# Optimization experiments

Measured on AMD Instinct MI355X. Metric: run time of the kernel, lower is better.

## Reference

```python
"""Hybrid bidirectional encoder block (Griffin/Hawk-style parallel gated merge).

One trunk layer:
  u   = RMSNorm(h)
  z   = u @ W_in            single combined projection, columns partitioned into
                            [B_a | C_a | V_a | Q | K | V | gate_a | gate_b]
  y_a = W_out_a( B_a * dwconv3_centred( C_a * V_a ) )            short gated conv mixer
  y_b = W_o( windowed GQA(rope(Q), rope(K), V), +-128 tokens, per-head sink )
  h   = h + W_mix( sigmoid(gate_a) * y_a + sigmoid(gate_b) * y_b )
  h   = h + W_down( silu(a) * b ),  [a|b] = dwconv3_centred(RMSNorm(h) @ W_up) + bias
Final RMSNorm.

Inputs: x (BATCH, SEQ, D_MODEL) float32 plus per-layer parameters stacked on a
leading DEPTH axis. Output: (BATCH, SEQ, D_MODEL).
"""
import jax, jax.numpy as jnp
from jax import lax
import numpy as np

D_MODEL = 2048
BATCH = 1
SEQ = 16384
DEPTH = 1

D_CONV = D_MODEL // 2
CONV_WIDTH = 3
N_HEADS = 16
N_KV_HEADS = 4
HEAD_DIM = 64
D_ATTN = N_HEADS * HEAD_DIM
D_KV = N_KV_HEADS * HEAD_DIM
WINDOW = 128
BLOCK = 128
ROPE_THETA = 10000.0
N_BRANCH = 2
D_FF = 5632
EPS = 1e-6

SPLIT_SIZES = (D_CONV, D_CONV, D_CONV, D_ATTN, D_KV, D_KV, D_MODEL, D_MODEL)
SPLIT_POINTS = tuple(int(p) for p in np.cumsum(SPLIT_SIZES)[:-1])
D_IN_PROJ = int(sum(SPLIT_SIZES))


def rmsnorm(x, g):
    xf = x.astype(jnp.float32)
    y = xf * lax.rsqrt(jnp.mean(xf * xf, axis=-1, keepdims=True) + EPS)
    return (y * g.astype(jnp.float32)).astype(x.dtype)


def centred_dwconv3(x, w):
    xp = jnp.pad(x, ((0, 0), (1, 1), (0, 0)))
    return xp[:, :-2] * w[0] + xp[:, 1:-1] * w[1] + xp[:, 2:] * w[2]


def rope(x, seq_len):
    half = HEAD_DIM // 2
    inv_freq = ROPE_THETA ** (-jnp.arange(0, half, dtype=jnp.float32) / half)
    ang = jnp.arange(seq_len, dtype=jnp.float32)[:, None] * inv_freq[None, :]
    cos = jnp.cos(ang)[None, :, None, :]
    sin = jnp.sin(ang)[None, :, None, :]
    xf = x.astype(jnp.float32)
    x1, x2 = xf[..., :half], xf[..., half:]
    out = jnp.concatenate([x1 * cos - x2 * sin, x2 * cos + x1 * sin], axis=-1)
    return out.astype(x.dtype)


def banded_window_attention(q, k, v, sink):
    b, s = q.shape[0], q.shape[1]
    nb = s // BLOCK
    grp = N_HEADS // N_KV_HEADS
    qb = q.reshape(b, nb, BLOCK, N_KV_HEADS, grp, HEAD_DIM)
    pad = ((0, 0), (BLOCK, BLOCK), (0, 0), (0, 0))
    kp = jnp.pad(k, pad).reshape(b, nb + 2, BLOCK, N_KV_HEADS, HEAD_DIM)
    vp = jnp.pad(v, pad).reshape(b, nb + 2, BLOCK, N_KV_HEADS, HEAD_DIM)
    kb = jnp.concatenate([kp[:, :-2], kp[:, 1:-1], kp[:, 2:]], axis=2)
    vb = jnp.concatenate([vp[:, :-2], vp[:, 1:-1], vp[:, 2:]], axis=2)
    scale = HEAD_DIM ** -0.5
    scores = jnp.einsum('bnqkgd,bnskd->bnkgqs', qb, kb).astype(jnp.float32) * scale
    blk = jnp.arange(nb)[:, None, None]
    qpos = blk * BLOCK + jnp.arange(BLOCK)[None, :, None]
    kpos = (blk - 1) * BLOCK + jnp.arange(3 * BLOCK)[None, None, :]
    mask = (jnp.abs(kpos - qpos) <= WINDOW) & (kpos >= 0) & (kpos < s)
    scores = jnp.where(mask[None, :, None, None], scores, -jnp.inf)
    sk = sink.astype(jnp.float32).reshape(1, 1, N_KV_HEADS, grp, 1)
    m = jnp.maximum(jnp.max(scores, axis=-1), sk)
    p = jnp.exp(scores - m[..., None])
    denom = jnp.sum(p, axis=-1) + jnp.exp(sk - m)
    p = (p / denom[..., None]).astype(v.dtype)
    out = jnp.einsum('bnkgqs,bnskd->bnqkgd', p, vb)
    return out.reshape(b, s, N_HEADS, HEAD_DIM)


def setup_inputs(seed: int = 0) -> dict:
    key = jax.random.key(seed)
    ks = jax.random.split(key, 16)
    f32 = jnp.float32

    def nrm(k, shape, fan_in):
        return jax.random.normal(k, shape, f32) * (fan_in ** -0.5)

    x = jax.random.normal(ks[0], (BATCH, SEQ, D_MODEL), f32)
    return {
        "x": x,
        "norm_mix_g": 1.0 + 0.02 * jax.random.normal(ks[1], (DEPTH, D_MODEL), f32),
        "w_in": nrm(ks[2], (DEPTH, D_MODEL, D_IN_PROJ), D_MODEL),
        "b_gate": 0.02 * jax.random.normal(ks[3], (DEPTH, N_BRANCH * D_MODEL), f32),
        "conv_a_w": nrm(ks[4], (DEPTH, CONV_WIDTH, D_CONV), CONV_WIDTH),
        "w_out_a": nrm(ks[5], (DEPTH, D_CONV, D_MODEL), D_CONV),
        "sink_logits": 0.5 * jax.random.normal(ks[6], (DEPTH, N_HEADS), f32),
        "w_o_attn": nrm(ks[7], (DEPTH, D_ATTN, D_MODEL), D_ATTN),
        "w_mix_out": nrm(ks[8], (DEPTH, D_MODEL, D_MODEL), D_MODEL),
        "norm_ffn_g": 1.0 + 0.02 * jax.random.normal(ks[9], (DEPTH, D_MODEL), f32),
        "ffn_w_up": nrm(ks[10], (DEPTH, D_MODEL, 2 * D_FF), D_MODEL),
        "ffn_conv_w": nrm(ks[11], (DEPTH, CONV_WIDTH, 2 * D_FF), CONV_WIDTH),
        "ffn_conv_b": 0.02 * jax.random.normal(ks[12], (DEPTH, 2 * D_FF), f32),
        "ffn_w_down": nrm(ks[13], (DEPTH, D_FF, D_MODEL), D_FF),
        "norm_final_g": 1.0 + 0.02 * jax.random.normal(ks[14], (D_MODEL,), f32),
    }


def reference(x, norm_mix_g, w_in, b_gate, conv_a_w, w_out_a, sink_logits, w_o_attn,
              w_mix_out, norm_ffn_g, ffn_w_up, ffn_conv_w, ffn_conv_b, ffn_w_down,
              norm_final_g):
    b, s, _ = x.shape
    h = x
    for l in range(DEPTH):
        u = rmsnorm(h, norm_mix_g[l])
        z = u @ w_in[l]
        b_a, c_a, v_a, q, k, v, gl_a, gl_b = jnp.split(z, SPLIT_POINTS, axis=-1)
        y_a = (b_a * centred_dwconv3(c_a * v_a, conv_a_w[l])) @ w_out_a[l]
        q = rope(q.reshape(b, s, N_HEADS, HEAD_DIM), s)
        k = rope(k.reshape(b, s, N_KV_HEADS, HEAD_DIM), s)
        v = v.reshape(b, s, N_KV_HEADS, HEAD_DIM)
        att = banded_window_attention(q, k, v, sink_logits[l])
        y_b = att.reshape(b, s, D_ATTN) @ w_o_attn[l]
        g_a = jax.nn.sigmoid(gl_a + b_gate[l, :D_MODEL])
        g_b = jax.nn.sigmoid(gl_b + b_gate[l, D_MODEL:])
        h = h + (g_a * y_a + g_b * y_b) @ w_mix_out[l]
        u2 = rmsnorm(h, norm_ffn_g[l])
        up = centred_dwconv3(u2 @ ffn_w_up[l], ffn_conv_w[l]) + ffn_conv_b[l]
        a, gv = up[..., :D_FF], up[..., D_FF:]
        h = h + (jax.nn.silu(a) * gv) @ ffn_w_down[l]
    return rmsnorm(h, norm_final_g)
```

## Files before the change

kernel.hip:

```cpp
#include <hip/hip_runtime.h>
#include <hip/hip_cooperative_groups.h>
#include <cstdio>
#include <cstdint>
namespace cg = cooperative_groups;
#ifndef MK_N_LAUNCHES
#define MK_N_LAUNCHES 1
#endif

namespace pg8 {
#define PG8_LAS __attribute__((address_space(3)))
typedef unsigned short bf16_t;
typedef short bf16x8 __attribute__((ext_vector_type(8)));
typedef float f32x4 __attribute__((ext_vector_type(4)));
typedef unsigned u32x4 __attribute__((ext_vector_type(4)));
constexpr int BM = 256, BK = 64, HALF = 128, HTB = HALF * BK * 2  , STAGE_BYTES = 8 * HTB, NXCD = 8, WGM = 8;

__host__ __device__ __forceinline__ int lds_byte(int r, int c) { const int st = (r >> 4) * 2 + (c >> 5), rr = r & 15, cc = c & 31, ob = rr * 64 + cc * 2; return st * 1024 + (ob ^ (((ob >> 9) & 1) << 5)); }
__host__ __device__ __forceinline__ void stage_rc(int b, int& R, int& C) { const int st = b / 1024, sb = b % 1024, swz = sb ^ (((sb >> 9) & 1) << 5); R = (st >> 1) * 16 + swz / 64; C = (st & 1) * 32 + (swz % 64) / 2; }
__host__ __device__ __forceinline__ int perm32(int rho) { const int n = rho >> 4, i = rho & 15; return 8 * (i >> 2) + 4 * n + (i & 3); }

struct Unit { int pm, pn; };
struct Gemm { const bf16_t* A; const bf16_t* Bt; int M, N, K; };

struct StaticOrder {
// ... 206 lines not shown
                const f32x4 r0 = *(const f32x4*)(rstd1 + tok0), r1 = *(const f32x4*)(rstd1 + tok0 + 4);
#pragma unroll
                for (int ai = 0; ai < 2; ++ai)
#pragma unroll
                    for (int m = 0; m < 4; ++m) {
                        const int d = ai * 128 + wr * 64 + m * 16 + fr;
                        const f32x4 v0 = acc[ai][bj][m][0] * r0, v1 = acc[ai][bj][m][1] * r1;
                        u32x4 w; w.x = cvt_pk_bf16(v0[0], v0[1]); w.y = cvt_pk_bf16(v0[2], v0[3]); w.z = cvt_pk_bf16(v1[0], v1[1]); w.w = cvt_pk_bf16(v1[2], v1[3]);
                        *(u32x4*)(vT + (size_t)d * SEQ + tok0) = w;
                    }
            }
            return;
        }
        const int kind = u.pn < 12 ? 0 : (u.pn < 17 ? 1 : 2);
#pragma unroll
        for (int ai = 0; ai < 2; ++ai)
#pragma unroll
            for (int m = 0; m < 4; ++m) {
                const int row = u.pm * 256 + ai * 128 + wr * 64 + m * 16 + fr;
                const float rs = rstd1[row];
                bf16_t* zr = z + (size_t)row * DIN;
#pragma unroll
                for (int bj = 0; bj < 2; ++bj) {
                    const int col0 = u.pn * 256 + bj * 128 + wc * 32 + 8 * fq;
                    f32x4 v0 = acc[ai][bj][m][0] * rs, v1 = acc[ai][bj][m][1] * rs;
                    if (kind == 1) {
                        const int hb = col0 & ~63, G4 = ((col0 & 63) >> 3) * 4;
                        const f32x4 cs = *(const f32x4*)(cosT + (size_t)row * 32 + G4), sn = *(const f32x4*)(sinT + (size_t)row * 32 + G4);
                        f32x4 o0 = v0 * cs - v1 * sn, o1 = v1 * cs + v0 * sn;
                        if (u.pn < 16) { o0 = o0 * QSCALE; o1 = o1 * QSCALE; }
                        u32x2 w0, w1; w0.x = cvt_pk_bf16(o0[0], o0[1]); w0.y = cvt_pk_bf16(o0[2], o0[3]); w1.x = cvt_pk_bf16(o1[0], o1[1]); w1.y = cvt_pk_bf16(o1[2], o1[3]);
                        *(u32x2*)(zr + hb + G4) = w0; *(u32x2*)(zr + hb + 32 + G4) = w1;
                    } else {
                        if (kind == 2) {
                            const f32x4 b0 = *(const f32x4*)(bgate + (col0 - C_GA)), b1 = *(const f32x4*)(bgate + (col0 - C_GA) + 4);
                            v0 = v0 + b0; v1 = v1 + b1;
#pragma unroll
                            for (int j = 0; j < 4; ++j) { v0[j] = sigmoidf_(v0[j]); v1[j] = sigmoidf_(v1[j]); }
                        }
                        u32x4 w; w.x = cvt_pk_bf16(v0[0], v0[1]); w.y = cvt_pk_bf16(v0[2], v0[3]); w.z = cvt_pk_bf16(v1[0], v1[1]); w.w = cvt_pk_bf16(v1[2], v1[3]);
                        *(u32x4*)(zr + col0) = w;
                    }
                }
            }
    }
};
struct Epi3 {
    static constexpr bool PERM = true, PERMA = false, AFTER_DRAIN = false;
    const bf16_t* z; bf16_t* P; bf16_t* mb;
    __device__ __forceinline__ void operator()(const f32x4 (&acc)[2][2][4][2], const Unit& u, int wr, int wc, int fr, int fq) const {
        const bool second = u.pm >= 64; const int pm = u.pm & 63, pn = u.pn & 7;
#pragma unroll
        for (int ai = 0; ai < 2; ++ai)
#pragma unroll
            for (int m = 0; m < 4; ++m) {
                const int row = pm * 256 + ai * 128 + wr * 64 + m * 16 + fr;
#pragma unroll
                for (int bj = 0; bj < 2; ++bj) {
                    const int col0 = pn * 256 + bj * 128 + wc * 32 + 8 * fq;
                    float g[8]; unpack8(*(const u32x4*)(z + (size_t)row * DIN + (second ? C_GB : C_GA) + col0), g);
                    float v[8];
#pragma unroll
                    for (int j = 0; j < 4; ++j) { v[j] = acc[ai][bj][m][0][j] * g[j]; v[4 + j] = acc[ai][bj][m][1][j] * g[4 + j]; }
                    if (second) {
                        float p[8]; unpack8(*(const u32x4*)(P + (size_t)row * DM + col0), p);
#pragma unroll
                        for (int j = 0; j < 8; ++j) v[j] += p[j];
                        *(u32x4*)(mb + (size_t)row * DM + col0) = pack8(v);
                    } else {
                        *(u32x4*)(P + (size_t)row * DM + col0) = pack8(v);
                    }
                }
            }
    }
};
struct EpiRes {
    static constexpr bool PERM = true, PERMA = false, AFTER_DRAIN = false;
    const float* hin; float* hout; bf16_t* hb; float* ssq;
    __device__ __forceinline__ void operator()(const f32x4 (&acc)[2][2][4][2], const Unit& u, int wr, int wc, int fr, int fq) const {
#pragma unroll
        for (int ai = 0; ai < 2; ++ai)
#pragma unroll
            for (int m = 0; m < 4; ++m) {
                const int row = u.pm * 256 + ai * 128 + wr * 64 + m * 16 + fr;
                float ss = 0.f;
#pragma unroll
                for (int bj = 0; bj < 2; ++bj) {
                    const int col0 = u.pn * 256 + bj * 128 + wc * 32 + 8 * fq;
                    const size_t off = (size_t)row * DM + col0;
                    const f32x4 h0 = *(const f32x4*)(hin + off) + acc[ai][bj][m][0], h1 = *(const f32x4*)(hin + off + 4) + acc[ai][bj][m][1];
                    *(f32x4*)(hout + off) = h0; *(f32x4*)(hout + off + 4) = h1;
                    ss += (h0[0] * h0[0] + h0[1] * h0[1]) + (h0[2] * h0[2] + h0[3] * h0[3]) + (h1[0] * h1[0] + h1[1] * h1[1]) + (h1[2] * h1[2] + h1[3] * h1[3]);
                    if (hb) { u32x4 w; w.x = cvt_pk_bf16(h0[0], h0[1]); w.y = cvt_pk_bf16(h0[2], h0[3]); w.z = cvt_pk_bf16(h1[0], h1[1]); w.w = cvt_pk_bf16(h1[2], h1[3]); *(u32x4*)(hb + off) = w; }
                }
                ss += __shfl_xor(ss, 16); ss += __shfl_xor(ss, 32);
                if (fq == 0) unsafeAtomicAdd(ssq + row, ss);
            }
    }
};
struct Epi5F {
    static constexpr bool PERM = true, PERMA = true, AFTER_DRAIN = false;
    bf16_t* act; bf16_t* edge; const float* ssq2; const float* cw; const float* cb;
    __device__ __forceinline__ void operator()(const f32x4 (&acc)[2][2][4][2], const Unit& u, int wr, int wc, int fr, int fq) const {
        const int ch0 = u.pn * 128 + wc * 32 + 8 * fq;
#pragma unroll
        for (int ai = 0; ai < 2; ++ai) {
            const int rbase = u.pm * 256 + ai * 128 + wr * 64, slab = rbase >> 6;
            const f32x4 sq = *(const f32x4*)(ssq2 + rbase + 4 * fr);
            float rs[4];
#pragma unroll
            for (int m = 0; m < 4; ++m) rs[m] = 1.0f / sqrtf(sq[m] * (1.0f / DM) + EPS);
            f32x4 V[2][4][2];
#pragma unroll
            for (int bj = 0; bj < 2; ++bj)
#pragma unroll
                for (int m = 0; m < 4; ++m)
#pragma unroll
                    for (int n = 0; n < 2; ++n) V[bj][m][n] = acc[ai][bj][m][n] * rs[m];
            if (fr == 0 || fr == 15) {
                const int e0 = fr == 0 ? 0 : 2;
#pragma unroll
                for (int e = 0; e < 2; ++e)
#pragma unroll
                    for (int bj = 0; bj < 2; ++bj) {
                        const f32x4 v0 = fr == 0 ? V[bj][e][0] : V[bj][2 + e][0], v1 = fr == 0 ? V[bj][e][1] : V[bj][2 + e][1];
                        u32x4 w; w.x = cvt_pk_bf16(v0[0], v0[1]); w.y = cvt_pk_bf16(v0[2], v0[3]); w.z = cvt_pk_bf16(v1[0], v1[1]); w.w = cvt_pk_bf16(v1[2], v1[3]);
                        *(u32x4*)(edge + ((size_t)((slab * 4 + e0 + e) * 2 + bj)) * DFF + ch0) = w;
                    }
            }
            u32x2 PK[4][2];
#pragma unroll
            for (int n = 0; n < 2; ++n) {
                f32x4 O[2][4];
#pragma unroll
                for (int bj = 0; bj < 2; ++bj) {
                    f32x4 pv, nx;
#pragma unroll
                    for (int j = 0; j < 4; ++j) { pv[j] = __shfl_up(V[bj][3][n][j], 1, 16); nx[j] = __shfl_down(V[bj][0][n][j], 1, 16); }
                    const int pc = bj * DFF + ch0 + 4 * n;
                    const f32x4 w0 = *(const f32x4*)(cw + pc), w1 = *(const f32x4*)(cw + 2 * DFF + pc), w2 = *(const f32x4*)(cw + 4 * DFF + pc), bb = *(const f32x4*)(cb + pc);
                    O[bj][0] = w0 * pv + w1 * V[bj][0][n] + w2 * V[bj][1][n] + bb;
                    O[bj][1] = w0 * V[bj][0][n] + w1 * V[bj][1][n] + w2 * V[bj][2][n] + bb;
                    O[bj][2] = w0 * V[bj][1][n] + w1 * V[bj][2][n] + w2 * V[bj][3][n] + bb;
                    O[bj][3] = w0 * V[bj][2][n] + w1 * V[bj][3][n] + w2 * nx + bb;
                }
#pragma unroll
                for (int m = 0; m < 4; ++m) {
                    float r[4];
#pragma unroll
                    for (int j = 0; j < 4; ++j) { const float A = O[0][m][j]; r[j] = A * sigmoidf_(A) * O[1][m][j]; }
                    PK[m][n].x = cvt_pk_bf16(r[0], r[1]); PK[m][n].y = cvt_pk_bf16(r[2], r[3]);
                }
            }
#pragma unroll
            for (int m = 0; m < 4; ++m) {
                u32x4 w; w.x = PK[m][0].x; w.y = PK[m][0].y; w.z = PK[m][1].x; w.w = PK[m][1].y;
                *(u32x4*)(act + (size_t)(rbase + 4 * fr + m) * DFF + ch0) = w;
            }
        }
    }
};

enum { RM_ID = 0, RM_WIN = 1, RM_UP = 2 };
template <int RM> __device__ __forceinline__ int rowmap(int n) {
    if (RM == RM_WIN) { if (n >= C_Q && n < C_V) { const int base = n & ~63, d = n & 63; return base + 8 * ((d & 31) >> 2) + 4 * (d >> 5) + (d & 3); } return n; }
    if (RM == RM_UP) { const int isgv = n >= DFF ? 1 : 0; const int cc = n - DFF * isgv; return 256 * (cc >> 7) + 128 * isgv + (cc & 127); }
    return n;
}
template <int RM> __device__ __forceinline__ void p0_transpose_item(const float* W, const float* gk, int K, int N, bf16_t* WT, int row_off, LAS float* scr, int item, int lane) {
    const int nblk = N / 64, kb = item / nblk, nb = item - kb * nblk, k0 = 64 * kb, n0 = 64 * nb;
    const int r = lane >> 4, n4 = (lane & 15) * 4;
    f32x4 v[16];
#pragma unroll
    for (int i = 0; i < 16; ++i) v[i] = *(const f32x4*)(W + (size_t)(k0 + 4 * i + r) * N + n0 + n4);
#pragma unroll
    for (int i = 0; i < 16; ++i) {
        const int kk = 4 * i + r; f32x4 w = v[i]; if (gk) w = w * gk[k0 + kk];
        LAS float* d = scr + kk * 65 + n4; d[0] = w[0]; d[1] = w[1]; d[2] = w[2]; d[3] = w[3];
    }
    asm volatile("s_waitcnt lgkmcnt(0)" ::: "memory");
    const int c = lane & 7;
#pragma unroll
    for (int j = 0; j < 8; ++j) { const int n = (lane >> 3) + 8 * j; const LAS float* s = scr + (8 * c) * 65 + n;
        u32x4 o; o.x = cvt_pk_bf16(s[0 * 65], s[1 * 65]); o.y = cvt_pk_bf16(s[2 * 65], s[3 * 65]); o.z = cvt_pk_bf16(s[4 * 65], s[5 * 65]); o.w = cvt_pk_bf16(s[6 * 65], s[7 * 65]);
        *(u32x4*)(WT + (size_t)(row_off + rowmap<RM>(n0 + n)) * K + k0 + 8 * c) = o; }
    asm volatile("s_waitcnt lgkmcnt(0)" ::: "memory");
}

struct Args { const float* in[15]; float* out; unsigned char* ws; int ph_lo, ph_hi; };

__device__ __forceinline__ void phase_prologue(const Args& a, LAS unsigned char* lds, int tid, int lane, int wave, int vcu, int G) {
    unsigned char* ws = a.ws;
    LAS float* scr = (LAS float*)(lds + wave * 16640);
    const int gw = vcu * NWAVES + wave, NGW = G * NWAVES;
    constexpr int I_IN = (DM / 64) * (DIN / 64), I_OA = (DCONV / 64) * (DM / 64), I_OB = (DATT / 64) * (DM / 64), I_MIX = (DM / 64) * (DM / 64), I_UP = (DM / 64) * (2 * DFF / 64), I_DN = (DFF / 64) * (DM / 64);
    constexpr int NITEMS = I_IN + I_OA + I_OB + I_MIX + I_UP + I_DN;
    for (int it = gw; it < NITEMS; it += NGW) {
        int r = it;
        if (r < I_IN) { p0_transpose_item<RM_WIN>(a.in[2], a.in[1], DM, DIN, (bf16_t*)(ws + WS_WIN), 0, scr, r, lane); continue; } r -= I_IN;
        if (r < I_OA) { p0_transpose_item<RM_ID>(a.in[5], nullptr, DCONV, DM, (bf16_t*)(ws + WS_BT3), 0, scr, r, lane); continue; } r -= I_OA;
        if (r < I_OB) { p0_transpose_item<RM_ID>(a.in[7], nullptr, DATT, DM, (bf16_t*)(ws + WS_BT3), DM, scr, r, lane); continue; } r -= I_OB;
        if (r < I_MIX) { p0_transpose_item<RM_ID>(a.in[8], nullptr, DM, DM, (bf16_t*)(ws + WS_WMIX), 0, scr, r, lane); continue; } r -= I_MIX;
        if (r < I_UP) { p0_transpose_item<RM_UP>(a.in[10], a.in[9], DM, 2 * DFF, (bf16_t*)(ws + WS_WUP), 0, scr, r, lane); continue; } r -= I_UP;
        p0_transpose_item<RM_ID>(a.in[13], nullptr, DFF, DM, (bf16_t*)(ws + WS_WDOWN), 0, scr, r, lane);
    }
    const float* x = a.in[0]; bf16_t* xb = (bf16_t*)(ws + WS_XB); float* rstd1 = (float*)(ws + WS_RSTD1);
    for (int m = gw; m < SEQ; m += NGW) {
        const f32x4* xr = (const f32x4*)(x + (size_t)m * DM) + lane; f32x4 v[8]; float s = 0.f;
#pragma unroll
        for (int j = 0; j < 8; ++j) { v[j] = xr[64 * j]; s += (v[j][0] * v[j][0] + v[j][1] * v[j][1]) + (v[j][2] * v[j][2] + v[j][3] * v[j][3]); }
        s = wave_sum(s);
        u32x2* o8 = (u32x2*)(xb + (size_t)m * DM) + lane;
#pragma unroll
        for (int j = 0; j < 8; ++j) { u32x2 w; w.x = cvt_pk_bf16(v[j][0], v[j][1]); w.y = cvt_pk_bf16(v[j][2], v[j][3]); o8[64 * j] = w; }
        if (lane == 0) rstd1[m] = 1.0f / sqrtf(s * (1.0f / DM) + EPS);
    }
    const int gt = vcu * NTHREADS + tid, NGT = G * NTHREADS;
    float* cosT = (float*)(ws + WS_COS); float* sinT = (float*)(ws + WS_SIN);
    for (int idx = gt; idx < SEQ * 32; idx += NGT) {
        const int t = idx >> 5, i = idx & 31;
        double f = 1.0; for (int k = 0; k < i; ++k) f *= 0.7498942093324559;
        const float inv = (float)f; const float angf = (float)t * inv;
        const double ang = (double)angf;
        const double kq = __builtin_rint(ang * 0.6366197723675814);
        double y = __builtin_fma(-kq, 1.5707963267948966, ang); y = __builtin_fma(-kq, 6.123233995736766e-17, y);
        const double y2 = y * y;
        double sp = -1.0 / 1307674368000.0; sp = sp * y2 + 1.0 / 6227020800.0; sp = sp * y2 - 1.0 / 39916800.0; sp = sp * y2 + 1.0 / 362880.0; sp = sp * y2 - 1.0 / 5040.0; sp = sp * y2 + 1.0 / 120.0; sp = sp * y2 - 1.0 / 6.0; sp = sp * y2 + 1.0; sp = sp * y;
        double cp = 1.0 / 20922789888000.0; cp = cp * y2 - 1.0 / 87178291200.0; cp = cp * y2 + 1.0 / 479001600.0; cp = cp * y2 - 1.0 / 3628800.0; cp = cp * y2 + 1.0 / 40320.0; cp = cp * y2 - 1.0 / 720.0; cp = cp * y2 + 1.0 / 24.0; cp = cp * y2 - 0.5; cp = cp * y2 + 1.0;
        const int q = ((int)kq) & 3;
        const double sv = (q == 0) ? sp : (q == 1) ? cp : (q == 2) ? -sp : -cp;
        const double cv = (q == 0) ? cp : (q == 1) ? -sp : (q == 2) ? -cp : sp;
        cosT[idx] = (float)cv; sinT[idx] = (float)sv;
    }
    float* ssq2 = (float*)(ws + WS_SSQ2); float* ssq3 = (float*)(ws + WS_SSQ3);
    for (int idx = gt; idx < SEQ; idx += NGT) { ssq2[idx] = 0.f; ssq3[idx] = 0.f; }
}

__device__ __forceinline__ void load_cv(const bf16_t* z, int t, int c0, float (&cv)[8]) {
    if (t < 0 || t >= SEQ) {
#pragma unroll
        for (int j = 0; j < 8; ++j) cv[j] = 0.f;
        return;
    }
    float c[8], v[8]; unpack8(*(const u32x4*)(z + (size_t)t * DIN + C_CA + c0), c); unpack8(*(const u32x4*)(z + (size_t)t * DIN + C_VA + c0), v);
#pragma unroll
    for (int j = 0; j < 8; ++j) cv[j] = c[j] * v[j];
}
__device__ __forceinline__ void phase_mixer(const Args& a, int lane, int gw, int NGW) {
    const bf16_t* z = (const bf16_t*)(a.ws + WS_Z); bf16_t* ya = (bf16_t*)a.out; const float* cw = a.in[4];
    for (int it = gw; it < (SEQ / 16) * 2; it += NGW) {
        const int t0 = (it >> 1) * 16, c0 = (it & 1) * 512 + 8 * lane;
        float w0[8], w1[8], w2[8];
#pragma unroll
        for (int j = 0; j < 8; ++j) { w0[j] = cw[c0 + j]; w1[j] = cw[DCONV + c0 + j]; w2[j] = cw[2 * DCONV + c0 + j]; }
        float prev[8], cur[8], nxt[8];
        load_cv(z, t0 - 1, c0, prev); load_cv(z, t0, c0, cur);
        for (int t = t0; t < t0 + 16; ++t) {
            load_cv(z, t + 1, c0, nxt);
            float b[8]; unpack8(*(const u32x4*)(z + (size_t)t * DIN + C_BA + c0), b);
            float o[8];
#pragma unroll
            for (int j = 0; j < 8; ++j) { o[j] = b[j] * (w0[j] * prev[j] + w1[j] * cur[j] + w2[j] * nxt[j]); prev[j] = cur[j]; cur[j] = nxt[j]; }
            *(u32x4*)(ya + (size_t)t * DCONV + c0) = pack8(o);
        }
    }
}

constexpr int KROW = 144, VROW = 656, KWIN = 320, LDS_KB = KWIN * KROW;
__device__ __forceinline__ void attn_unit(LAS unsigned char* lds, const bf16_t* z, const bf16_t* vT, bf16_t* att, const float* sink, int kh, int qb, int tid) {
    asm volatile("" : "+v"(tid));
    const int lane = tid & 63, wid = __builtin_amdgcn_readfirstlane(tid >> 6), l31 = lane & 31, hi = lane >> 5;
    const int q0 = qb * 64;
#pragma unroll
    for (int i = 0; i < 5; ++i) {
        const int id = tid + 512 * i, r = id >> 3, ch = id & 7, t = q0 - 128 + r;
        u32x4 v = (u32x4){0u, 0u, 0u, 0u};
        if (t >= 0 && t < SEQ) v = *(const u32x4*)(z + (size_t)t * DIN + C_K + 64 * kh + 8 * ch);
        *(LAS u32x4*)(lds + r * KROW + ch * 16) = v;
    }
#pragma unroll
    for (int i = 0; i < 5; ++i) {
        const int id = tid + 512 * i, d = id / 40, ch = id - d * 40, t = q0 - 128 + 8 * ch;
        u32x4 v = (u32x4){0u, 0u, 0u, 0u};
        if (t >= 0 && t < SEQ) v = *(const u32x4*)(vT + (size_t)(64 * kh + d) * SEQ + t);
        *(LAS u32x4*)(lds + LDS_KB + d * VROW + ch * 16) = v;
    }
    __syncthreads();
    const int g = wid >> 1, sb = wid & 1, head = 4 * kh + g, q0w = q0 + 32 * sb;
    bf16x8 qr[4];
#pragma unroll
    for (int ds = 0; ds < 4; ++ds) qr[ds] = *(const bf16x8*)(z + (size_t)(q0w + l31) * DIN + C_Q + head * 64 + 16 * ds + 8 * hi);
    const int pi = (l31 & 0x13) | ((l31 & 4) << 1) | ((l31 & 8) >> 1);
    f32x16 s[9];
#pragma unroll
    for (int tl = 0; tl < 9; ++tl) {
        const LAS unsigned char* kp = lds + (32 * (sb + tl) + pi) * KROW + 16 * hi;
        f32x16 acc = (f32x16){0.f, 0.f, 0.f, 0.f, 0.f, 0.f, 0.f, 0.f, 0.f, 0.f, 0.f, 0.f, 0.f, 0.f, 0.f, 0.f};
#pragma unroll
        for (int ds = 0; ds < 4; ++ds) { const bf16x8 kf = *(const LAS bf16x8*)(kp + 32 * ds); acc = __builtin_amdgcn_mfma_f32_32x32x16_bf16(kf, qr[ds], acc, 0, 0, 0); }
        s[tl] = acc;
    }
    const float sinkl = sink[head] * LOG2E;
    float mx = sinkl;
    const int qpos = q0w + l31;
#pragma unroll
    for (int tl = 0; tl < 9; ++tl)
#pragma unroll
        for (int r = 0; r < 16; ++r) {
            const int kpos = q0w - 128 + 32 * tl + 16 * (r >> 3) + 8 * hi + (r & 7);
            const int dlt = kpos - qpos;
            const bool ok = (dlt >= -128) && (dlt <= 128) && (kpos >= 0) && (kpos < SEQ);
            const float v = ok ? s[tl][r] : -INFINITY;
            s[tl][r] = v; mx = fmaxf(mx, v);
        }
    mx = fmaxf(mx, __shfl_xor(mx, 32));
    float sum = 0.f;
#pragma unroll
    for (int tl = 0; tl < 9; ++tl)
#pragma unroll
        for (int r = 0; r < 16; ++r) { const float p = __builtin_amdgcn_exp2f(s[tl][r] - mx); s[tl][r] = p; sum += p; }
    sum += __shfl_xor(sum, 32);
    const float inv = 1.0f / (sum + __builtin_amdgcn_exp2f(sinkl - mx));
    f32x16 o[2];
    o[0] = (f32x16){0.f, 0.f, 0.f, 0.f, 0.f, 0.f, 0.f, 0.f, 0.f, 0.f, 0.f, 0.f, 0.f, 0.f, 0.f, 0.f}; o[1] = o[0];
#pragma unroll
    for (int tl = 0; tl < 9; ++tl)
#pragma unroll
        for (int s2 = 0; s2 < 2; ++s2) {
            u32x4 pw; pw.x = cvt_pk_bf16(s[tl][8 * s2 + 0], s[tl][8 * s2 + 1]); pw.y = cvt_pk_bf16(s[tl][8 * s2 + 2], s[tl][8 * s2 + 3]);
            pw.z = cvt_pk_bf16(s[tl][8 * s2 + 4], s[tl][8 * s2 + 5]); pw.w = cvt_pk_bf16(s[tl][8 * s2 + 6], s[tl][8 * s2 + 7]);
            const bf16x8 pb = __builtin_bit_cast(bf16x8, pw);
#pragma unroll
            for (int db = 0; db < 2; ++db) {
                const bf16x8 vf = *(const LAS bf16x8*)(lds + LDS_KB + (32 * db + l31) * VROW + (32 * (sb + tl) + 16 * s2 + 8 * hi) * 2);
                o[db] = __builtin_amdgcn_mfma_f32_32x32x16_bf16(vf, pb, o[db], 0, 0, 0);
            }
        }
    bf16_t* orow = att + (size_t)(q0w + l31) * DATT + head * 64;
#pragma unroll
    for (int db = 0; db < 2; ++db)
#pragma unroll
        for (int rg = 0; rg < 4; ++rg) {
            u32x2 w; w.x = cvt_pk_bf16(o[db][4 * rg + 0] * inv, o[db][4 * rg + 1] * inv); w.y = cvt_pk_bf16(o[db][4 * rg + 2] * inv, o[db][4 * rg + 3] * inv);
            *(u32x2*)(orow + 32 * db + 8 * rg + 4 * hi) = w;
        }
    __syncthreads();
}

__device__ __forceinline__ void load_edge(const bf16_t* edge, int slab, int e, int bj, int ch, float (&f)[8]) {
    if (slab < 0 || slab >= SEQ / 64) {
#pragma unroll
        for (int j = 0; j < 8; ++j) f[j] = 0.f;
        return;
    }
    unpack8(*(const u32x4*)(edge + ((size_t)((slab * 4 + e) * 2 + bj)) * DFF + ch), f);
}
__device__ __forceinline__ void phase_fixup(const Args& a, int gt, int NGT) {
    const bf16_t* edge = (const bf16_t*)(a.ws + WS_EDGE); bf16_t* act = (bf16_t*)(a.ws + WS_ACT); const float* cw = a.in[11]; const float* cb = a.in[12];
    for (int idx = gt; idx < (SEQ / 64) * 2 * (DFF / 8); idx += NGT) {
        const int rowi = idx / (DFF / 8), chunk = idx - rowi * (DFF / 8), slab = rowi >> 1, last = rowi & 1, ch = 8 * chunk;
        const int row = 64 * slab + (last ? 63 : 0);
        float o[2][8];
#pragma unroll
        for (int bj = 0; bj < 2; ++bj) {
            float p[8], c[8], n[8];
            if (last) { load_edge(edge, slab, 2, bj, ch, p); load_edge(edge, slab, 3, bj, ch, c); load_edge(edge, slab + 1, 0, bj, ch, n); }
            else      { load_edge(edge, slab - 1, 3, bj, ch, p); load_edge(edge, slab, 0, bj, ch, c); load_edge(edge, slab, 1, bj, ch, n); }
            const int pc = bj * DFF + ch;
#pragma unroll
            for (int j = 0; j < 8; ++j) o[bj][j] = cw[pc + j] * p[j] + cw[2 * DFF + pc + j] * c[j] + cw[4 * DFF + pc + j] * n[j] + cb[pc + j];
        }
        float r[8];
#pragma unroll
        for (int j = 0; j < 8; ++j) r[j] = o[0][j] * sigmoidf_(o[0][j]) * o[1][j];
        *(u32x4*)(act + (size_t)row * DFF + ch) = pack8(r);
    }
}

constexpr size_t WS_BAR = 196608 + 256;
__device__ __forceinline__ void grid_barrier(unsigned* cnt, unsigned target) {
    asm volatile("s_waitcnt vmcnt(0)" ::: "memory");
    __syncthreads();
    if (threadIdx.x == 0) {
        __builtin_amdgcn_fence(__ATOMIC_RELEASE, "agent");
        asm volatile("s_waitcnt vmcnt(0)" ::: "memory");
        __hip_atomic_fetch_add(cnt, 1u, __ATOMIC_RELAXED, __HIP_MEMORY_SCOPE_AGENT);
        while (__hip_atomic_load(cnt, __ATOMIC_RELAXED, __HIP_MEMORY_SCOPE_AGENT) < target) __builtin_amdgcn_s_sleep(2);
        __builtin_amdgcn_fence(__ATOMIC_ACQUIRE, "agent");
        asm volatile("s_waitcnt vmcnt(0)" ::: "memory");
    }
    __syncthreads();
}

__global__ void __launch_bounds__(NTHREADS, 2) fwd_megakernel(Args args) {
    extern __shared__ __attribute__((aligned(16))) unsigned char lds_raw[];
    LAS unsigned char* lds = (LAS unsigned char*)lds_raw;
    const int tid = threadIdx.x, lane = tid & 63, wave = __builtin_amdgcn_readfirstlane(tid >> 6);
    const int G = gridDim.x, bx = blockIdx.x;
    const int vcu = (G % 8 == 0) ? (bx % 8) * (G / 8) + bx / 8 : bx;
    const int gw = vcu * NWAVES + wave, NGW = G * NWAVES;
    unsigned char* ws = args.ws;
    const int lo = args.ph_lo, hi = args.ph_hi;
#define IN(k) (lo <= (k) && (k) < hi)
    unsigned* barw = (unsigned*)(ws + WS_BAR); unsigned nbar = 0;
#define SEAM(k) do { if (IN(k) && IN((k) + 1)) { nbar += (unsigned)G; grid_barrier(barw, nbar); } } while (0)

    if (IN(0)) {
        if (bx == 0 && tid == 0) __hip_atomic_store(barw, 0u, __ATOMIC_RELAXED, __HIP_MEMORY_SCOPE_AGENT);
        phase_prologue(args, lds, tid, lane, wave, vcu, G);
#ifdef PROBE_DUP_P0
        __syncthreads(); phase_prologue(args, lds, tid, lane, wave, vcu, G);
#endif
    }
    if (IN(0) && IN(1)) { cg::this_grid().sync(); }
    if (IN(1)) {
        Gemm g{(const bf16_t*)(ws + WS_XB), (const bf16_t*)(ws + WS_WIN), SEQ, DIN, DM}; Sched1 S; S.init(G, bx);
        Epi1 E{(bf16_t*)(ws + WS_Z), (bf16_t*)(ws + WS_VT), (const float*)(ws + WS_RSTD1), (const float*)(ws + WS_COS), (const float*)(ws + WS_SIN), args.in[3]};
        pg8::gemm_phase<Epi1, Sched1, true, true>(lds, g, S, E);
    }
    SEAM(1);
    if (IN(2)) {
        phase_mixer(args, lane, gw, NGW);
        const bf16_t* z = (const bf16_t*)(ws + WS_Z); const bf16_t* vT = (const bf16_t*)(ws + WS_VT); bf16_t* att = (bf16_t*)args.out + (size_t)SEQ * DCONV;
        for (int u = vcu; u < NKV * (SEQ / 64); u += G) attn_unit(lds, z, vT, att, args.in[6], u & 3, u >> 2, tid);
#ifdef PROBE_DUP_ATT
        for (int u = vcu; u < NKV * (SEQ / 64); u += G) attn_unit(lds, z, vT, att, args.in[6], u & 3, u >> 2, tid);
#endif
#ifdef PROBE_DUP_MIX
        phase_mixer(args, lane, gw, NGW);
#endif
    }
    SEAM(2);
    if (IN(3)) {
        Gemm g{(const bf16_t*)args.out, (const bf16_t*)(ws + WS_BT3), 2 * SEQ, 2 * DM, DCONV}; Sched3 S; S.init(G, bx);
        Epi3 E{(const bf16_t*)(ws + WS_Z), (bf16_t*)args.out + (size_t)2 * SEQ * DCONV, (bf16_t*)(ws + WS_MB)};
        pg8::gemm_phase<Epi3, Sched3, true, true>(lds, g, S, E);
    }
    SEAM(3);
    if (IN(4)) {
        Gemm g{(const bf16_t*)(ws + WS_MB), (const bf16_t*)(ws + WS_WMIX), SEQ, DM, DM}; pg8::StaticOrder S; S.init(SEQ, DM, G, bx);
        EpiRes E{args.in[0], args.out, (bf16_t*)(ws + WS_H1B), (float*)(ws + WS_SSQ2)};
        pg8::gemm_phase<EpiRes, pg8::StaticOrder, true, true>(lds, g, S, E);
    }
    SEAM(4);
    if (IN(5)) {
        Gemm g{(const bf16_t*)(ws + WS_H1B), (const bf16_t*)(ws + WS_WUP), SEQ, 2 * DFF, DM}; pg8::StaticOrder S; S.init(SEQ, 2 * DFF, G, bx);
        Epi5F E{(bf16_t*)(ws + WS_ACT), (bf16_t*)(ws + WS_EDGE), (const float*)(ws + WS_SSQ2), args.in[11], args.in[12]};
        pg8::gemm_phase<Epi5F, pg8::StaticOrder, true, true>(lds, g, S, E);
    }
    SEAM(5);
    if (IN(6)) { phase_fixup(args, vcu * NTHREADS + tid, G * NTHREADS); }
    SEAM(6);
    if (IN(7)) {
        Gemm g{(const bf16_t*)(ws + WS_ACT), (const bf16_t*)(ws + WS_WDOWN), SEQ, DM, DFF}; pg8::StaticOrder S; S.init(SEQ, DM, G, bx);
        EpiRes E{args.out, args.out, nullptr, (float*)(ws + WS_SSQ3)};
        pg8::gemm_phase<EpiRes, pg8::StaticOrder, true, true>(lds, g, S, E);
    }
    SEAM(7);
#ifdef PROBE_BARS
    for (int rep = 0; rep < 10; ++rep) { nbar += (unsigned)G; grid_barrier(barw, nbar); }
#endif
    if (IN(8)) {
        const float* ssq3 = (const float*)(ws + WS_SSQ3); const float* gf = args.in[14];
        for (int m = gw; m < SEQ; m += NGW) {
            const float rs = 1.0f / sqrtf(ssq3[m] * (1.0f / DM) + EPS);
            f32x4* xr = (f32x4*)(args.out + (size_t)m * DM) + lane; const f32x4* gr = (const f32x4*)gf + lane;
#pragma unroll
            for (int j = 0; j < 8; ++j) { const f32x4 v = xr[64 * j] * rs * gr[64 * j]; xr[64 * j] = v; }
        }
    }
#undef IN
#undef SEAM
}

constexpr int N_PHASES = 9;
extern "C" void kernel_launch(void* const* d_in, const int* in_sizes, int n_in, void* d_out, int out_size, void* d_ws, size_t ws_size, hipStream_t stream) {
    static int grid = 0;
    if (grid == 0) {
        if (n_in != 15 || in_sizes[0] != SEQ * DM || out_size != SEQ * DM || ws_size < WS_END) { fprintf(stderr, "kernel_launch: unexpected shapes / workspace (n_in %d, in0 %d, out %d, ws %zu)\n", n_in, n_in > 0 ? in_sizes[0] : -1, out_size, ws_size); grid = -1; return; }
        int dev = 0, cus = 0;
        if (hipGetDevice(&dev) != hipSuccess || hipDeviceGetAttribute(&cus, hipDeviceAttributeMultiprocessorCount, dev) != hipSuccess) { grid = -1; return; }
        if (hipFuncSetAttribute((const void*)fwd_megakernel, hipFuncAttributeMaxDynamicSharedMemorySize, LDS_BYTES) != hipSuccess) { fprintf(stderr, "kernel_launch: hipFuncSetAttribute failed\n"); grid = -1; return; }
        int per_cu = 0;
        if (hipOccupancyMaxActiveBlocksPerMultiprocessor(&per_cu, (const void*)fwd_megakernel, NTHREADS, LDS_BYTES) != hipSuccess || per_cu < 1) { fprintf(stderr, "kernel_launch: occupancy query says %d blocks per CU\n", per_cu); (void)hipGetLastError(); }
        grid = cus;
    }
    if (grid < 0) return;
    Args a{};
    for (int i = 0; i < 15; ++i) a.in[i] = (const float*)d_in[i];
    a.out = (float*)d_out; a.ws = (unsigned char*)d_ws;
#if MK_N_LAUNCHES == 1
    a.ph_lo = 0; a.ph_hi = N_PHASES;
    void* kargs[] = {&a};
    hipError_t e = hipLaunchCooperativeKernel((const void*)fwd_megakernel, dim3(grid), dim3(NTHREADS), kargs, LDS_BYTES, stream);
    if (e != hipSuccess) fprintf(stderr, "kernel_launch: cooperative launch failed: %s (grid %d)\n", hipGetErrorString(e), grid);
#else
    for (int ph = 0; ph < N_PHASES; ++ph) {
        a.ph_lo = ph; a.ph_hi = ph + 1;
        hipLaunchKernelGGL(fwd_megakernel, dim3(grid), dim3(NTHREADS), LDS_BYTES, stream, a);
    }
#endif
}
```

Baseline: 2.164 ms.

## Use hierarchical per-XCD grid barrier and skip interior attention masking

Replaces the flat atomic grid barrier with a two-level barrier: each workgroup arrives on a per-XCD counter, and one representative per XCD then synchronises on a top-level counter. The aim is to cut cross-die atomic contention at each phase seam. Separately, attention query blocks away from the sequence edges now use a simplified band mask that only touches the first and last key tiles, which reduces per-element compare work. The new barrier adds spin timeouts, relies on a hardware register read for the XCD id and stores state in LDS, so it brings correctness and hang risk.

New measurement: 2.038 ms. -5.8%, faster.

```diff
diff --git a/kernel.hip b/kernel.hip
--- a/kernel.hip
+++ b/kernel.hip
@@ -532,17 +532,30 @@
     }
     const float sinkl = sink[head] * LOG2E;
     float mx = sinkl;
-    const int qpos = q0w + l31;
-#pragma unroll
-    for (int tl = 0; tl < 9; ++tl)
+    if (q0 < 128 || q0 + 192 > SEQ) {
+        const int qpos = q0w + l31;
+#pragma unroll
+        for (int tl = 0; tl < 9; ++tl)
+#pragma unroll
+            for (int r = 0; r < 16; ++r) {
+                const int kpos = q0w - 128 + 32 * tl + 16 * (r >> 3) + 8 * hi + (r & 7);
+                const int dlt = kpos - qpos;
+                const bool ok = (dlt >= -128) && (dlt <= 128) && (kpos >= 0) && (kpos < SEQ);
+                const float v = ok ? s[tl][r] : -INFINITY;
+                s[tl][r] = v; mx = fmaxf(mx, v);
+            }
+    } else {
 #pragma unroll
         for (int r = 0; r < 16; ++r) {
-            const int kpos = q0w - 128 + 32 * tl + 16 * (r >> 3) + 8 * hi + (r & 7);
-            const int dlt = kpos - qpos;
-            const bool ok = (dlt >= -128) && (dlt <= 128) && (kpos >= 0) && (kpos < SEQ);
-            const float v = ok ? s[tl][r] : -INFINITY;
-            s[tl][r] = v; mx = fmaxf(mx, v);
-        }
+            const int kk = 16 * (r >> 3) + 8 * hi + (r & 7);
+            s[0][r] = (kk >= l31) ? s[0][r] : -INFINITY;
+            s[8][r] = (kk <= l31) ? s[8][r] : -INFINITY;
+        }
+#pragma unroll
+        for (int tl = 0; tl < 9; ++tl)
+#pragma unroll
+            for (int r = 0; r < 16; ++r) mx = fmaxf(mx, s[tl][r]);
+    }
     mx = fmaxf(mx, __shfl_xor(mx, 32));
     float sum = 0.f;
 #pragma unroll
@@ -607,7 +620,75 @@
     }
 }
 
-constexpr size_t WS_BAR = 196608 + 256;
+#define XB_TMO      128
+#define XB_XCNT(j)  (256  + 64 * (j))
+#define XB_XSUB(j)  (1280 + 64 * (j))
+#define XB_XGEN(j)  (2304 + 64 * (j))
+#define XB_TOP      3328
+#define XB_TOPGEN   3392
+#define XCD_BAR_WORDS 3456
+#define XB_SPIN_CAP (1u << 18)
+
+__device__ __forceinline__ unsigned xb_ld(unsigned* p)              { return __hip_atomic_load(p, __ATOMIC_RELAXED, __HIP_MEMORY_SCOPE_AGENT); }
+__device__ __forceinline__ unsigned xb_add(unsigned* p, unsigned v) { return __hip_atomic_fetch_add(p, v, __ATOMIC_RELAXED, __HIP_MEMORY_SCOPE_AGENT); }
+__device__ __forceinline__ unsigned xb_xcc_id() { return (unsigned)__builtin_amdgcn_s_getreg((3 << 11) | 20) & 0xFu; }
+#define XB_SPIN(cond, bar) do { unsigned _sp = 0; while (cond) { __builtin_amdgcn_s_sleep(1); \
+    if ((++_sp & 255u) == 0u) { if (xb_ld(&(bar)[XB_TMO])) break; if (_sp > XB_SPIN_CAP) { atomicAdd(&(bar)[XB_TMO], 1u); break; } } } } while (0)
+
+struct XcdBarrier {
+    unsigned* bar; unsigned x;
+    volatile LAS unsigned* st;
+};
+
+__device__ __forceinline__ XcdBarrier xcd_barrier_post(unsigned* bar, volatile LAS unsigned* st) {
+    XcdBarrier b; b.bar = bar; b.x = xb_xcc_id(); b.st = st;
+    if (threadIdx.x == 0) (void)xb_add(&bar[XB_XCNT(b.x)], 1u);
+    return b;
+}
+__device__ __forceinline__ void xcd_barrier_complete(unsigned* bar, unsigned x, unsigned& nloc, unsigned& nx) {
+    const unsigned G = gridDim.x * gridDim.y * gridDim.z;
+    unsigned sum, cnt, mine, sp = 0u;
+    for (;;) {
+        sum = 0u; cnt = 0u; mine = 0u;
+#pragma unroll
+        for (unsigned j = 0; j < 16; ++j) { const unsigned c = xb_ld(&bar[XB_XCNT(j)]); sum += c; cnt += (c > 0u) ? 1u : 0u; mine = (j == x) ? c : mine; }
+        if (sum == G) break;
+        __builtin_amdgcn_s_sleep(1);
+        if ((++sp & 255u) == 0u) { if (xb_ld(&bar[XB_TMO])) break; if (sp > XB_SPIN_CAP) { atomicAdd(&bar[XB_TMO], 1u); break; } }
+    }
+    nloc = mine > 0u ? mine : 1u; nx = cnt > 0u ? cnt : 1u;
+}
+
+__device__ __forceinline__ void xcd_barrier(const XcdBarrier& b) {
+    asm volatile("s_waitcnt vmcnt(0)" ::: "memory");
+    __syncthreads();
+    if (threadIdx.x == 0) {
+        unsigned* bar = b.bar;
+        __builtin_amdgcn_s_waitcnt(0);
+        unsigned nloc = b.st[0], nx = b.st[1];
+        if (nloc == 0u) { xcd_barrier_complete(bar, b.x, nloc, nx); b.st[0] = nloc; b.st[1] = nx; }
+        const unsigned old = xb_add(&bar[XB_XSUB(b.x)], 1u);
+        const unsigned gen = old / nloc;
+        if (old + 1u == (gen + 1u) * nloc) {
+            __builtin_amdgcn_fence(__ATOMIC_RELEASE, "agent");
+            asm volatile("s_waitcnt vmcnt(0)" ::: "memory");
+            const unsigned og = xb_add(&bar[XB_TOP], 1u);
+            const unsigned tg = og / nx;
+            if (og + 1u == (tg + 1u) * nx) xb_add(&bar[XB_TOPGEN], 1u);
+            else XB_SPIN(xb_ld(&bar[XB_TOPGEN]) == tg, bar);
+            __builtin_amdgcn_fence(__ATOMIC_ACQUIRE, "agent");
+            xb_add(&bar[XB_XGEN(b.x)], 1u);
+            asm volatile("s_waitcnt vmcnt(0)" ::: "memory");
+        } else {
+            XB_SPIN(xb_ld(&bar[XB_XGEN(b.x)]) == gen, bar);
+            __builtin_amdgcn_fence(__ATOMIC_ACQUIRE, "agent");
+            asm volatile("s_waitcnt vmcnt(0)" ::: "memory");
+        }
+    }
+    __syncthreads();
+}
+
+constexpr size_t WS_BAR = 262144;
 __device__ __forceinline__ void grid_barrier(unsigned* cnt, unsigned target) {
     asm volatile("s_waitcnt vmcnt(0)" ::: "memory");
     __syncthreads();
@@ -632,21 +713,29 @@
     unsigned char* ws = args.ws;
     const int lo = args.ph_lo, hi = args.ph_hi;
 #define IN(k) (lo <= (k) && (k) < hi)
-    unsigned* barw = (unsigned*)(ws + WS_BAR); unsigned nbar = 0;
-#define SEAM(k) do { if (IN(k) && IN((k) + 1)) { nbar += (unsigned)G; grid_barrier(barw, nbar); } } while (0)
+    unsigned* barw = (unsigned*)(ws + WS_BAR);
+    volatile LAS unsigned* MISC = (volatile LAS unsigned*)(lds + (LDS_BYTES - 64));
+    if (tid == 0) { MISC[0] = 0u; MISC[1] = 0u; }
+    __syncthreads();
+    XcdBarrier bar; bar.bar = barw; bar.x = 0; bar.st = nullptr;
+#define SEAM(k) do { if (IN(k) && IN((k) + 1)) { xcd_barrier(bar); } } while (0)
 
     if (IN(0)) {
-        if (bx == 0 && tid == 0) __hip_atomic_store(barw, 0u, __ATOMIC_RELAXED, __HIP_MEMORY_SCOPE_AGENT);
+        if (bx == 0) { for (int i = tid; i < XCD_BAR_WORDS; i += NTHREADS) __hip_atomic_store(barw + i, 0u, __ATOMIC_RELAXED, __HIP_MEMORY_SCOPE_AGENT); }
         phase_prologue(args, lds, tid, lane, wave, vcu, G);
 #ifdef PROBE_DUP_P0
         __syncthreads(); phase_prologue(args, lds, tid, lane, wave, vcu, G);
 #endif
     }
-    if (IN(0) && IN(1)) { cg::this_grid().sync(); }
+    if (IN(0) && IN(1)) { cg::this_grid().sync(); bar = xcd_barrier_post(barw, MISC); }
     if (IN(1)) {
         Gemm g{(const bf16_t*)(ws + WS_XB), (const bf16_t*)(ws + WS_WIN), SEQ, DIN, DM}; Sched1 S; S.init(G, bx);
         Epi1 E{(bf16_t*)(ws + WS_Z), (bf16_t*)(ws + WS_VT), (const float*)(ws + WS_RSTD1), (const float*)(ws + WS_COS), (const float*)(ws + WS_SIN), args.in[3]};
+#ifdef PROBE_DUP_G1
+        _Pragma("unroll 1") for (int rep = 0; rep < (hi > 8 ? 2 : 1); ++rep) { __syncthreads(); pg8::gemm_phase<Epi1, Sched1, true, true>(lds, g, S, E); }
+#else
         pg8::gemm_phase<Epi1, Sched1, true, true>(lds, g, S, E);
+#endif
     }
     SEAM(1);
     if (IN(2)) {
@@ -664,7 +753,11 @@
     if (IN(3)) {
         Gemm g{(const bf16_t*)args.out, (const bf16_t*)(ws + WS_BT3), 2 * SEQ, 2 * DM, DCONV}; Sched3 S; S.init(G, bx);
         Epi3 E{(const bf16_t*)(ws + WS_Z), (bf16_t*)args.out + (size_t)2 * SEQ * DCONV, (bf16_t*)(ws + WS_MB)};
+#ifdef PROBE_DUP_G3
+        _Pragma("unroll 1") for (int rep = 0; rep < (hi > 8 ? 2 : 1); ++rep) { __syncthreads(); pg8::gemm_phase<Epi3, Sched3, true, true>(lds, g, S, E); }
+#else
         pg8::gemm_phase<Epi3, Sched3, true, true>(lds, g, S, E);
+#endif
     }
     SEAM(3);
     if (IN(4)) {
@@ -688,7 +781,7 @@
     }
     SEAM(7);
 #ifdef PROBE_BARS
-    for (int rep = 0; rep < 10; ++rep) { nbar += (unsigned)G; grid_barrier(barw, nbar); }
+    for (int rep = 0; rep < 10; ++rep) { xcd_barrier(bar); }
 #endif
     if (IN(8)) {
         const float* ssq3 = (const float*)(ws + WS_SSQ3); const float* gf = args.in[14];
@@ -724,6 +817,12 @@
     void* kargs[] = {&a};
     hipError_t e = hipLaunchCooperativeKernel((const void*)fwd_megakernel, dim3(grid), dim3(NTHREADS), kargs, LDS_BYTES, stream);
     if (e != hipSuccess) fprintf(stderr, "kernel_launch: cooperative launch failed: %s (grid %d)\n", hipGetErrorString(e), grid);
+#ifdef PROBE_PHASE
+    {
+        Args b = a; b.ph_lo = PROBE_PHASE; b.ph_hi = PROBE_PHASE + (PROBE_PHASE >= 0 ? 1 : 0); b.out = (float*)((unsigned char*)d_ws + 160 * MiB);
+        hipLaunchKernelGGL(fwd_megakernel, dim3(grid), dim3(NTHREADS), LDS_BYTES, stream, b);
+    }
+#endif
 #else
     for (int ph = 0; ph < N_PHASES; ++ph) {
         a.ph_lo = ph; a.ph_hi = ph + 1;
```
